# Optimization experiments

Hardware: AMD Instinct MI355X
Metric: run time of the kernel (lower is better)

Reference implementation:

```python
"""Hybrid bidirectional encoder trunk (Hymba-style parallel head groups), two layers, shared weights.

Each layer: x += W_out [DiffAttn(h) ; WindowGQA(h)],  h = RMSNorm(x)   (one combined input projection)
            x += W2 relu(W1 RMSNorm(x))^2
Final RMSNorm. T5 relative-position bias (32 bidirectional buckets, one table shared by all layers)
is added to every attention logit of both mixers.

Inputs : x_prompt (BATCH, SEQ, D_MODEL), x_sample (DEC_BATCH, DEC_SEQ, D_MODEL), weights.
Outputs: (y_prompt (BATCH, SEQ, D_MODEL), y_sample (DEC_BATCH, DEC_SEQ, D_MODEL)).
"""
import math
import jax, jax.numpy as jnp
from jax import lax
import numpy as np

D_MODEL = 2048
BATCH = 4
SEQ = 8192
DEPTH = 2
DEC_BATCH = 2
DEC_SEQ = 4096

HEAD_DIM = 128
N_DIFF_HEADS = 8
DIFF_QK_DIM = HEAD_DIM // 2
N_WIN_HEADS = 8
N_WIN_KV = 2
WIN_GROUP = N_WIN_HEADS // N_WIN_KV
WINDOW = 128
BLOCK = 128
N_BUCKETS = 32
MAX_DISTANCE = 128
D_FF = 4 * D_MODEL
EPS = 1e-6
NEG = -1e30
DIFF_WIDTH = N_DIFF_HEADS * HEAD_DIM
WIN_WIDTH = N_WIN_HEADS * HEAD_DIM
MIX_WIDTH = DIFF_WIDTH + WIN_WIDTH
WIN_KV_WIDTH = N_WIN_KV * HEAD_DIM
SPLITS = (DIFF_WIDTH, DIFF_WIDTH, DIFF_WIDTH, WIN_WIDTH, WIN_KV_WIDTH, WIN_KV_WIDTH)
IN_WIDTH = sum(SPLITS)
N_HEADS_TOTAL = N_DIFF_HEADS + N_WIN_HEADS


def rmsnorm(x, g):
    xf = x.astype(jnp.float32)
    y = xf * lax.rsqrt(jnp.mean(xf * xf, axis=-1, keepdims=True) + EPS) * g.astype(jnp.float32)
    return y.astype(x.dtype)


def t5_bucket(rel):
    nb = N_BUCKETS // 2
    ret = jnp.where(rel > 0, nb, 0)
    n = jnp.abs(rel)
    max_exact = nb // 2
    nf = jnp.maximum(n, 1).astype(jnp.float32)
    large = max_exact + (jnp.log(nf / max_exact) / math.log(MAX_DISTANCE / max_exact)
                         * (nb - max_exact)).astype(jnp.int32)
    large = jnp.minimum(large, nb - 1)
    return ret + jnp.where(n < max_exact, n, large)


def diff_attention(q, k, v, lam, lambda_init, subln_g, table):
    B, S = q.shape[0], q.shape[1]
    nblk = S // BLOCK
    scale = DIFF_QK_DIM ** -0.5
    k_pos = jnp.arange(S)
    qb = q.reshape(B, nblk, BLOCK, N_DIFF_HEADS, 2, DIFF_QK_DIM).transpose(1, 0, 2, 3, 4, 5)

    def one_block(args):
        qblk, n = args
        q_pos = n * BLOCK + jnp.arange(BLOCK)
        bias = table[t5_bucket(k_pos[None, :] - q_pos[:, None])]
        bias = bias.astype(jnp.float32).transpose(2, 0, 1)[:, None]
        s = jnp.einsum('bqhcd,bkhcd->bhcqk', qblk, k).astype(jnp.float32) * scale + bias
        p = jax.nn.softmax(s, axis=-1)
        w = p[:, :, 0] - lam * p[:, :, 1]
        return jnp.einsum('bhqk,bkhe->bqhe', w.astype(v.dtype), v)

    o = lax.map(one_block, (qb, jnp.arange(nblk)))
    o = o.transpose(1, 0, 2, 3, 4).reshape(B, S, N_DIFF_HEADS, HEAD_DIM)
    o = rmsnorm(o, subln_g) * (1.0 - lambda_init)
    return o.reshape(B, S, DIFF_WIDTH)


def window_attention(q, k, v, sink, table):
    B, S = q.shape[0], q.shape[1]
    nblk = S // BLOCK
    scale = HEAD_DIM ** -0.5
    qb = q.reshape(B, nblk, BLOCK, N_WIN_KV, WIN_GROUP, HEAD_DIM)

    def band(t):
        tp = jnp.pad(t, ((0, 0), (WINDOW, WINDOW), (0, 0), (0, 0)))
        tp = tp.reshape(B, nblk + 2, BLOCK, N_WIN_KV, HEAD_DIM)
        return jnp.concatenate([tp[:, :-2], tp[:, 1:-1], tp[:, 2:]], axis=2)

    kb, vb = band(k), band(v)
    rel = jnp.arange(3 * BLOCK)[None, :] - WINDOW - jnp.arange(BLOCK)[:, None]
    key_pos = jnp.arange(nblk)[:, None] * BLOCK + jnp.arange(3 * BLOCK)[None, :] - WINDOW
    mask = (jnp.abs(rel) <= WINDOW)[None] & ((key_pos >= 0) & (key_pos < S))[:, None, :]
    bias = table[t5_bucket(rel)].astype(jnp.float32)
    bias = bias.transpose(2, 0, 1).reshape(N_WIN_KV, WIN_GROUP, BLOCK, 3 * BLOCK)
    s = jnp.einsum('bnqkgd,bnjkd->bnkgqj', qb, kb).astype(jnp.float32) * scale + bias
    s = jnp.where(mask[None, :, None, None], s, NEG)
    sink_b = sink.astype(jnp.float32).reshape(N_WIN_KV, WIN_GROUP)[None, None, :, :, None, None]
    m = jnp.maximum(jnp.max(s, axis=-1, keepdims=True), sink_b)
    e = jnp.exp(s - m)
    p = e / (jnp.sum(e, axis=-1, keepdims=True) + jnp.exp(sink_b - m))
    o = jnp.einsum('bnkgqj,bnjkd->bnqkgd', p.astype(v.dtype), vb)
    return o.reshape(B, S, WIN_WIDTH)


def trunk(x, rel_bias, norm1_g, w_in, lambda_q1, lambda_k1, lambda_q2, lambda_k2,
          diff_subln_g, sink_logit, w_out, norm2_g, w_ff_in, w_ff_out, final_norm_g):
    B, S = x.shape[0], x.shape[1]
    table_a = rel_bias[:, :N_DIFF_HEADS]
    table_b = rel_bias[:, N_DIFF_HEADS:]
    cuts = [int(c) for c in np.cumsum(SPLITS)[:-1]]
    for l in range(DEPTH):
        lambda_init = 0.8 - 0.6 * math.exp(-0.3 * l)
        lam = (jnp.exp(jnp.sum(lambda_q1[l].astype(jnp.float32) * lambda_k1[l].astype(jnp.float32)))
               - jnp.exp(jnp.sum(lambda_q2[l].astype(jnp.float32) * lambda_k2[l].astype(jnp.float32)))
               + lambda_init)
        h = rmsnorm(x, norm1_g[l])
        proj = h @ w_in[l]
        qa, ka, va, qw, kw, vw = jnp.split(proj, cuts, axis=-1)
        qa = qa.reshape(B, S, N_DIFF_HEADS, 2, DIFF_QK_DIM)
        ka = ka.reshape(B, S, N_DIFF_HEADS, 2, DIFF_QK_DIM)
        va = va.reshape(B, S, N_DIFF_HEADS, HEAD_DIM)
        qw = qw.reshape(B, S, N_WIN_HEADS, HEAD_DIM)
        kw = kw.reshape(B, S, N_WIN_KV, HEAD_DIM)
        vw = vw.reshape(B, S, N_WIN_KV, HEAD_DIM)
        oa = diff_attention(qa, ka, va, lam, lambda_init, diff_subln_g[l], table_a)
        ow = window_attention(qw, kw, vw, sink_logit[l], table_b)
        x = x + jnp.concatenate([oa, ow], axis=-1) @ w_out[l]
        h2 = rmsnorm(x, norm2_g[l])
        x = x + jnp.square(jax.nn.relu(h2 @ w_ff_in[l])) @ w_ff_out[l]
    return rmsnorm(x, final_norm_g)


def setup_inputs(seed: int = 0) -> dict:
    key = jax.random.key(seed)
    ks = jax.random.split(key, 18)
    f32 = jnp.float32
    nrm = lambda k, shape, s: jax.random.normal(k, shape, f32) * s
    return {
        "x_prompt": nrm(ks[0], (BATCH, SEQ, D_MODEL), 1.0),
        "x_sample": nrm(ks[1], (DEC_BATCH, DEC_SEQ, D_MODEL), 1.0),
        "rel_bias": nrm(ks[2], (N_BUCKETS, N_HEADS_TOTAL), 0.5),
        "norm1_g": 1.0 + nrm(ks[3], (DEPTH, D_MODEL), 0.05),
        "w_in": nrm(ks[4], (DEPTH, D_MODEL, IN_WIDTH), D_MODEL ** -0.5),
        "lambda_q1": nrm(ks[5], (DEPTH, DIFF_QK_DIM), 0.1),
        "lambda_k1": nrm(ks[6], (DEPTH, DIFF_QK_DIM), 0.1),
        "lambda_q2": nrm(ks[7], (DEPTH, DIFF_QK_DIM), 0.1),
        "lambda_k2": nrm(ks[8], (DEPTH, DIFF_QK_DIM), 0.1),
        "diff_subln_g": 1.0 + nrm(ks[9], (DEPTH, HEAD_DIM), 0.05),
        "sink_logit": nrm(ks[10], (DEPTH, N_WIN_HEADS), 0.5),
        "w_out": nrm(ks[11], (DEPTH, MIX_WIDTH, D_MODEL), MIX_WIDTH ** -0.5),
        "norm2_g": 1.0 + nrm(ks[12], (DEPTH, D_MODEL), 0.05),
        "w_ff_in": nrm(ks[13], (DEPTH, D_MODEL, D_FF), D_MODEL ** -0.5),
        "w_ff_out": nrm(ks[14], (DEPTH, D_FF, D_MODEL), D_FF ** -0.5),
        "final_norm_g": 1.0 + nrm(ks[15], (D_MODEL,), 0.05),
    }


def reference(x_prompt, x_sample, rel_bias, norm1_g, w_in, lambda_q1, lambda_k1, lambda_q2,
              lambda_k2, diff_subln_g, sink_logit, w_out, norm2_g, w_ff_in, w_ff_out, final_norm_g):
    y_prompt = trunk(x_prompt, rel_bias, norm1_g, w_in, lambda_q1, lambda_k1, lambda_q2, lambda_k2,
                     diff_subln_g, sink_logit, w_out, norm2_g, w_ff_in, w_ff_out, final_norm_g)
    y_sample = trunk(x_sample, rel_bias, norm1_g, w_in, lambda_q1, lambda_k1, lambda_q2, lambda_k2,
                     diff_subln_g, sink_logit, w_out, norm2_g, w_ff_in, w_ff_out, final_norm_g)
    return (y_prompt, y_sample)
```

## Files before the change

kernel.hip:

```cpp
#include <hip/hip_runtime.h>
#include <hip/hip_bf16.h>
#include <hip/hip_cooperative_groups.h>
#include <cstdio>
#include <cstdint>
namespace cg = cooperative_groups;

#ifndef MK_MULTI
#define MK_MULTI 0
#endif


namespace pg8 {
#define PG8_LAS __attribute__((address_space(3)))
typedef unsigned short bf16_t;
typedef short bf16x8 __attribute__((ext_vector_type(8)));
typedef float f32x4 __attribute__((ext_vector_type(4)));
typedef unsigned u32x4 __attribute__((ext_vector_type(4)));
constexpr int BM = 256, BK = 64, HALF = 128, HTB = HALF * BK * 2  , STAGE_BYTES = 8 * HTB, NXCD = 8, WGM = 8;

__host__ __device__ __forceinline__ int lds_byte(int r, int c) { const int st = (r >> 4) * 2 + (c >> 5), rr = r & 15, cc = c & 31, ob = rr * 64 + cc * 2; return st * 1024 + (ob ^ (((ob >> 9) & 1) << 5)); }
__host__ __device__ __forceinline__ void stage_rc(int b, int& R, int& C) { const int st = b / 1024, sb = b % 1024, swz = sb ^ (((sb >> 9) & 1) << 5); R = (st >> 1) * 16 + swz / 64; C = (st & 1) * 32 + (swz % 64) / 2; }
__host__ __device__ __forceinline__ int perm32(int rho) { const int n = rho >> 4, i = rho & 15; return 8 * (i >> 2) + 4 * n + (i & 3); }

struct Unit { int pm, pn; };
// ... 239 lines not shown
  for (int r = 0; r < 16; ++r) p1[r] = fmaf(p1[r], Ce, off);
#pragma unroll
  for (int r = 0; r < 16; ++r) p0[r] = __builtin_amdgcn_exp2f(p0[r]);
}
__device__ __forceinline__ void finishSM(f32x16& p0, f32x16& p1, float alpha, float& l_reg, bf16x8& pa0, bf16x8& pa1, bf16x8& pa2, bf16x8& pa3) {
#pragma unroll
  for (int r = 0; r < 16; ++r) p1[r] = __builtin_amdgcn_exp2f(p1[r]);
  float ps = 0;
#pragma unroll
  for (int r = 0; r < 16; ++r) ps += p0[r];
#pragma unroll
  for (int r = 0; r < 16; ++r) ps += p1[r];
  { auto rr = __builtin_amdgcn_permlane32_swap(__float_as_uint(ps), __float_as_uint(ps), false, false);
    ps = __uint_as_float(rr[0]) + __uint_as_float(rr[1]); }
  l_reg = l_reg * alpha + ps;
#define PK4(P, BASE, OUT) do { unsigned a0 = cvtpk(P[BASE + 0], P[BASE + 1]), a1 = cvtpk(P[BASE + 2], P[BASE + 3]);   \
    unsigned b0 = cvtpk(P[BASE + 4], P[BASE + 5]), b1 = cvtpk(P[BASE + 6], P[BASE + 7]);                              \
    auto r0 = __builtin_amdgcn_permlane32_swap(a0, b0, false, false); auto r1 = __builtin_amdgcn_permlane32_swap(a1, b1, false, false); \
    u32x4 w = {r0[0], r1[0], r0[1], r1[1]}; OUT = *reinterpret_cast<bf16x8*>(&w); } while (0)
  PK4(p0, 0, pa0); PK4(p0, 8, pa1); PK4(p1, 0, pa2); PK4(p1, 8, pa3);
#undef PK4
}
__device__ __forceinline__ bf16x8 scale_bf16x8(bf16x8 v, float c) {
  u32x4 w = *reinterpret_cast<u32x4*>(&v), o;
#pragma unroll
  for (int i = 0; i < 4; ++i) { const float lo = __uint_as_float(w[i] << 16), hh = __uint_as_float(w[i] & 0xffff0000u); o[i] = cvtpk(lo * c, hh * c); }
  return *reinterpret_cast<bf16x8*>(&o);
}
template <int ND0> __device__ __forceinline__ void qkt(f32x16& p0, f32x16& p1, const char* Ks, const bf16x8* qr, int r32, int hi, int cboff, const f32x16& ci) {
#pragma unroll
  for (int d0 = 0; d0 < ND0; ++d0) { int cb = cboff + (d0 * 16 + hi * 8) * 2;
    bf16x8 b0 = *reinterpret_cast<const bf16x8*>(Ks + KSWZ(r32, cb));
    bf16x8 b1 = *reinterpret_cast<const bf16x8*>(Ks + KSWZ(32 + r32, cb));
    if (d0 == 0) { p0 = __builtin_amdgcn_mfma_f32_32x32x16_bf16(b0, qr[0], ci, 0, 0, 0); p1 = __builtin_amdgcn_mfma_f32_32x32x16_bf16(b1, qr[0], ci, 0, 0, 0); }
    else { p0 = __builtin_amdgcn_mfma_f32_32x32x16_bf16(b0, qr[d0], p0, 0, 0, 0); p1 = __builtin_amdgcn_mfma_f32_32x32x16_bf16(b1, qr[d0], p1, 0, 0, 0); } }
}
template <bool FIRST> __device__ __forceinline__ void partialSM2(f32x16& p0, f32x16& p1, float& m_ref, f32x16& negm, float& alpha) {
  float pmax = max3f(p0[0], p0[1], p1[0]), pmb = max3f(p0[2], p0[3], p1[1]);
  pmax = max3f(pmax, p1[2], p1[3]);
#pragma unroll
  for (int r = 4; r < 16; r += 4) { pmax = max3f(pmax, p0[r], p0[r + 1]); pmb = max3f(pmb, p0[r + 2], p0[r + 3]); pmax = max3f(pmax, p1[r], p1[r + 1]); pmb = max3f(pmb, p1[r + 2], p1[r + 3]); }
  pmax = max3f(pmax, pmb, pmb);
  { auto rr = __builtin_amdgcn_permlane32_swap(__float_as_uint(pmax), __float_as_uint(pmax), false, false);
    pmax = fmaxf(__uint_as_float(rr[0]), __uint_as_float(rr[1])); }
  alpha = 1.f;
  if (FIRST || !__builtin_expect(__all(pmax <= THR), 1)) {
    const float dl = FIRST ? pmax : fmaxf(pmax, 0.f); m_ref += dl; if (!FIRST) alpha = __builtin_amdgcn_exp2f(-dl);
#pragma unroll
    for (int r = 0; r < 16; ++r) { p0[r] -= dl; p1[r] -= dl; negm[r] -= dl; }
  }
#pragma unroll
  for (int r = 0; r < 16; ++r) p0[r] = __builtin_amdgcn_exp2f(p0[r]);
}
__device__ __forceinline__ int v_st(int k, int c) { const int kk = (k & ~0xC) | ((k & 4) << 1) | ((k & 8) >> 1); return ((kk >> 3) * 4 + (c >> 5)) * 512 + ((kk & 7) * 32 + (c & 31)) * 2; }
__device__ __forceinline__ int v_rd_base(int lane) { return ((lane & 3) << 3) | (((lane >> 2) & 3) << 6) | (((lane >> 4) & 1) << 5) | (((lane >> 5) & 1) << 8); }
constexpr int v_rd_off(int d0, int ks, int half) { return d0 * 512 + ks * 4096 + half * 2048; }
template <int OFF> __device__ __forceinline__ s16x4 tr_read(int vb) {
  s16x4 r; asm volatile("ds_read_b64_tr_b16 %0, %1 offset:%2" : "=&v"(r) : "v"(vb), "i"(OFF) : "memory"); return r;
}
#define VRD8(D0, L0, H0, L1, H1, L2, H2, L3, H3) do { L0 = tr_read<v_rd_off(D0, 0, 0)>(vb); H0 = tr_read<v_rd_off(D0, 0, 1)>(vb); L1 = tr_read<v_rd_off(D0, 1, 0)>(vb); H1 = tr_read<v_rd_off(D0, 1, 1)>(vb); \
    L2 = tr_read<v_rd_off(D0, 2, 0)>(vb); H2 = tr_read<v_rd_off(D0, 2, 1)>(vb); L3 = tr_read<v_rd_off(D0, 3, 0)>(vb); H3 = tr_read<v_rd_off(D0, 3, 1)>(vb); } while (0)
#define PK(L, H) (bf16x8){L[0], L[1], L[2], L[3], H[0], H[1], H[2], H[3]}
#define MMA4(OD, L0, H0, L1, H1, L2, H2, L3, H3) do { OD = __builtin_amdgcn_mfma_f32_32x32x16_bf16(pa0, PK(L0, H0), OD, 0, 0, 0); OD = __builtin_amdgcn_mfma_f32_32x32x16_bf16(pa1, PK(L1, H1), OD, 0, 0, 0); \
    OD = __builtin_amdgcn_mfma_f32_32x32x16_bf16(pa2, PK(L2, H2), OD, 0, 0, 0); OD = __builtin_amdgcn_mfma_f32_32x32x16_bf16(pa3, PK(L3, H3), OD, 0, 0, 0); } while (0)
__device__ __forceinline__ void pv_d0(f32x16* o, int vb, bf16x8 pa0, bf16x8 pa1, bf16x8 pa2, bf16x8 pa3) {
  s16x4 a0, a1, a2, a3, a4, a5, a6, a7, b0, b1, b2, b3, b4, b5, b6, b7;
  VRD8(0, a0, a1, a2, a3, a4, a5, a6, a7);
  VRD8(1, b0, b1, b2, b3, b4, b5, b6, b7);
  asm volatile("s_waitcnt lgkmcnt(8)" ::: "memory"); SBAR();
  MMA4(o[0], a0, a1, a2, a3, a4, a5, a6, a7); SBAR();
  VRD8(2, a0, a1, a2, a3, a4, a5, a6, a7);
  asm volatile("s_waitcnt lgkmcnt(8)" ::: "memory"); SBAR();
  MMA4(o[1], b0, b1, b2, b3, b4, b5, b6, b7); SBAR();
  VRD8(3, b0, b1, b2, b3, b4, b5, b6, b7);
  asm volatile("s_waitcnt lgkmcnt(8)" ::: "memory"); SBAR();
  MMA4(o[2], a0, a1, a2, a3, a4, a5, a6, a7); SBAR();
  asm volatile("s_waitcnt lgkmcnt(0)" ::: "memory"); SBAR();
  MMA4(o[3], b0, b1, b2, b3, b4, b5, b6, b7);
}
__device__ __forceinline__ void pv_partial(f32x16* o, int vb, bf16x8 pa0, bf16x8 pa1, bf16x8 pa2, bf16x8 pa3, f32x16& p0, f32x16& p1, float& m_ref, f32x16& negm, float& alpha) {
  s16x4 a0, a1, a2, a3, a4, a5, a6, a7, b0, b1, b2, b3, b4, b5, b6, b7;
  VRD8(0, a0, a1, a2, a3, a4, a5, a6, a7);
  VRD8(1, b0, b1, b2, b3, b4, b5, b6, b7);
  asm volatile("s_waitcnt lgkmcnt(8)" ::: "memory"); SBAR();
  MMA4(o[0], a0, a1, a2, a3, a4, a5, a6, a7);
  float pmax = max3f(p0[0], p0[1], p1[0]), pmb = max3f(p0[2], p0[3], p1[1]);
  pmax = max3f(pmax, p1[2], p1[3]);
#pragma unroll
  for (int r = 4; r < 16; r += 4) { pmax = max3f(pmax, p0[r], p0[r + 1]); pmb = max3f(pmb, p0[r + 2], p0[r + 3]); pmax = max3f(pmax, p1[r], p1[r + 1]); pmb = max3f(pmb, p1[r + 2], p1[r + 3]); }
  pmax = max3f(pmax, pmb, pmb);
  SBAR();
  VRD8(2, a0, a1, a2, a3, a4, a5, a6, a7);
  asm volatile("s_waitcnt lgkmcnt(8)" ::: "memory"); SBAR();
  MMA4(o[1], b0, b1, b2, b3, b4, b5, b6, b7);
  { auto rr = __builtin_amdgcn_permlane32_swap(__float_as_uint(pmax), __float_as_uint(pmax), false, false);
    pmax = fmaxf(__uint_as_float(rr[0]), __uint_as_float(rr[1])); }
  alpha = 1.f;
  if (!__builtin_expect(__all(pmax <= THR), 1)) {
    const float dl = fmaxf(pmax, 0.f); m_ref += dl; alpha = __builtin_amdgcn_exp2f(-dl);
#pragma unroll
    for (int r = 0; r < 16; ++r) { p0[r] -= dl; p1[r] -= dl; negm[r] -= dl; }
  }
  SBAR();
  VRD8(3, b0, b1, b2, b3, b4, b5, b6, b7);
  asm volatile("s_waitcnt lgkmcnt(8)" ::: "memory"); SBAR();
  MMA4(o[2], a0, a1, a2, a3, a4, a5, a6, a7);
#pragma unroll
  for (int r = 0; r < 8; ++r) p0[r] = __builtin_amdgcn_exp2f(p0[r]);
  SBAR();
  asm volatile("s_waitcnt lgkmcnt(0)" ::: "memory"); SBAR();
  MMA4(o[3], b0, b1, b2, b3, b4, b5, b6, b7);
#pragma unroll
  for (int r = 8; r < 16; ++r) p0[r] = __builtin_amdgcn_exp2f(p0[r]);
}
#undef VRD8
#undef PK
#undef MMA4

template <int MODE, int ORD>
__device__ __forceinline__ void attn_unit(const bf16* __restrict__ Qb, const bf16* __restrict__ Kh, const bf16* __restrict__ Vh, bf16* __restrict__ Ob,
                                          int qpos0, int kbeg, int NT, const float* __restrict__ tabsrc, float sinkv, float lam, float oscale,
                                          const float* __restrict__ subg, char* lds) {
  constexpr int ND0 = MODE == 0 ? 4 : 8;
  const float C = (MODE == 0 ? 0.125f : 0.08838834764831845f) * LOG2E;
  int tid_ = threadIdx.x; asm volatile("" : "+v"(tid_));
  const int tid = tid_, wid = __builtin_amdgcn_readfirstlane(tid >> 6), lane = tid & 63; int r32 = lane & 31, hi = lane >> 5;
  const int wq = MODE == 0 ? (wid & 3) : wid, cst = MODE == 0 ? (wid >> 2) : 0;
  char* V_lds = lds + OFF_V; char* K_lds = lds + OFF_K;
  float* wsf = (float*)(lds + OFF_WS) + wid * 64; float* li_l = wsf; float* al_l = wsf + 32;
  float* tab = (float*)(lds + OFF_TAB);
  __syncthreads();
  if (wid >= 4) __builtin_amdgcn_s_setprio(1);
  if (tid < 257) tab[tid] = tabsrc[t5_bucket(tid - 128) * 16] * LOG2E;
  float m_reg = MODE == 0 ? 0.f : sinkv * LOG2E, l_reg = MODE == 0 ? 0.f : 1.f;
  f32x16 o[4] = {}; bf16x8 qr[ND0];
  const bf16* Qw = Qb + (long)(wq * 32 + r32) * LDP + cst * 64 + hi * 8;
#pragma unroll
  for (int d0 = 0; d0 < ND0; ++d0) qr[d0] = scale_bf16x8(ld8(Qw + d0 * 16), C);
  const int qpos = qpos0 + wq * 32 + r32;
  const int qw0 = qpos0 + wq * 32;
  const int cboff = cst * 128;
  int sr = tid >> 4, sc = (tid & 15) * 8, vst0 = v_st(sr, sc), vst1 = v_st(32 + sr, sc);
  int vb0 = (int)(uintptr_t)V_lds + v_rd_base(lane);
  const bf16* Kg = Kh + (long)kbeg * LDP; const bf16* Vg = Vh + (long)kbeg * LDP;
  struct { bf16x8 vs0, vs1, ks0, ks1; } sr_[1];
#define SLOAD(i, k0) do { sr_[i].vs0 = ld8(&Vg[(long)((k0) + sr) * LDP + sc]); sr_[i].vs1 = ld8(&Vg[(long)((k0) + 32 + sr) * LDP + sc]); \
    sr_[i].ks0 = ld8(&Kg[(long)((k0) + sr) * LDP + sc]); sr_[i].ks1 = ld8(&Kg[(long)((k0) + 32 + sr) * LDP + sc]); } while (0)
#define SWRITE(off, i) do { *(bf16x8*)(V_lds + (off) + vst0) = sr_[i].vs0;          \
    *(bf16x8*)(V_lds + (off) + vst1) = sr_[i].vs1; int kc = sc * 2;               \
    *(bf16x8*)(K_lds + (off) + KSWZ(sr, kc)) = sr_[i].ks0;                       \
    *(bf16x8*)(K_lds + (off) + KSWZ(32 + sr, kc)) = sr_[i].ks1; } while (0)
#define SWAIT() asm volatile("s_waitcnt vmcnt(0)" ::: "memory")
#define RESC(a) do { if (__any((a) < 1.f)) { if (hi == 0) al_l[r32] = (a); asm volatile("s_waitcnt lgkmcnt(0)" ::: "memory"); \
    _Pragma("unroll") for (int d = 0; d < 4; ++d) _Pragma("unroll") for (int r = 0; r < 16; ++r) o[d][r] *= al_l[crow(r, hi)]; } } while (0)
  float bL, bR, be_cur = 0.f; f32x16 negm;
#pragma unroll
  for (int r = 0; r < 16; ++r) negm[r] = -m_reg;
#define TCLS(t) const int k0_ = kbeg + (t) * KVBLK; const int rmax_ = k0_ + 63 - qw0, rmin_ = k0_ - qw0 - 31; const bool near_ = (MODE == 1) || (rmax_ > -128 && rmin_ < 128)
#define SETBE(t) do { TCLS(t); const float bt_ = near_ ? 0.f : ((rmax_ <= -128) ? bL : bR); \
    if (bt_ != be_cur) { const float d_ = bt_ - be_cur; _Pragma("unroll") for (int r = 0; r < 16; ++r) negm[r] += d_; be_cur = bt_; } } while (0)
#define BIAS(P0, P1, t) do { TCLS(t); (void)rmin_; (void)rmax_; \
    if (near_) { asm volatile("" ::: "memory");     \
      const int base_ = k0_ - qpos + 128 + 4 * hi; \
      _Pragma("unroll") for (int r = 0; r < 16; ++r) { const int i0 = base_ + (r & 3) + 8 * (r >> 2), i1 = i0 + 32; \
        const int c0 = i0 < 0 ? 0 : (i0 > 256 ? 256 : i0), c1 = i1 < 0 ? 0 : (i1 > 256 ? 256 : i1); \
        const float t0 = P0[r] + tab[c0], t1 = P1[r] + tab[c1]; \
        if (MODE == 1) { P0[r] = (i0 == c0) ? t0 : NEGB; P1[r] = (i1 == c1) ? t1 : NEGB; } else { P0[r] = t0; P1[r] = t1; } } \
      asm volatile("" ::: "memory"); } } while (0)
  f32x16 pA0, pA1, pB0, pB1; float alA, alB; bf16x8 pa0, pa1, pa2, pa3;
  constexpr int SE = 0, SO = 0;
  SLOAD(SE, 0); asm volatile("s_waitcnt vmcnt(0)" ::: "memory"); SWRITE(0, SE); __syncthreads();
  bL = tab[0]; bR = tab[256];
  SETBE(0); qkt<ND0>(pA0, pA1, K_lds, qr, r32, hi, cboff, negm); BIAS(pA0, pA1, 0); partialSM2<MODE == 0>(pA0, pA1, m_reg, negm, alA);
  SLOAD(SO, KVBLK);
  SWAIT(); SWRITE(SLOT, SO); __syncthreads();
  int op = 0, oc = SLOT, on = 2 * SLOT;
#define ROT() do { const int t_ = op; op = oc; oc = on; on = t_; } while (0)
#define TILE_STEP1(PN0, PN1, ALN, PO0, PO1, ALO, TN, LOADS) do { \
      SBAR(); finishSM(PO0, PO1, ALO, l_reg, pa0, pa1, pa2, pa3); SBAR(); LOADS; SETBE(TN); SBAR(); qkt<ND0>(PN0, PN1, K_lds + oc, qr, r32, hi, cboff, negm); SBAR(); \
      BIAS(PN0, PN1, TN); partialSM2<false>(PN0, PN1, m_reg, negm, ALN); SBAR(); pv_d0(o, vb0 + op, pa0, pa1, pa2, pa3); } while (0)
#define MAIN_LOOP(TS) do { \
  for (int j = 1; j + 1 < NT; j += 2) { \
    TS(pB0, pB1, alB, pA0, pA1, alA, j, SLOAD(SO, (j + 1) * KVBLK)); \
    SWAIT(); SWRITE(on, SE); RESC(alB); __syncthreads(); ROT(); \
    TS(pA0, pA1, alA, pB0, pB1, alB, j + 1, SLOAD(SE, (j + 2) * KVBLK)); \
    SWAIT(); SWRITE(on, SO); RESC(alA); __syncthreads(); ROT(); \
  } \
  TS(pB0, pB1, alB, pA0, pA1, alA, NT - 1, (void)0); } while (0)
#define TILE_STEPX(PN0, PN1, ALN, PO0, PO1, ALO, TN, LOADS) do { \
      SBAR(); LOADS; SETBE(TN); SBAR(); qkt<ND0>(PN0, PN1, K_lds + oc, qr, r32, hi, cboff, negm); finishSM(PO0, PO1, ALO, l_reg, pa0, pa1, pa2, pa3); SBAR(); \
      BIAS(PN0, PN1, TN); SBAR(); pv_partial(o, vb0 + op, pa0, pa1, pa2, pa3, PN0, PN1, m_reg, negm, ALN); } while (0)
  MAIN_LOOP(TILE_STEPX);
#undef MAIN_LOOP
#undef TILE_STEPX
#undef TILE_STEP1
#undef SETBE
#undef TCLS
  RESC(alB);
  finishSM(pB0, pB1, alB, l_reg, pa0, pa1, pa2, pa3); SBAR();
  pv_d0(o, vb0 + oc, pa0, pa1, pa2, pa3);
#undef ROT
  if (hi == 0) li_l[r32] = l_reg; asm volatile("s_waitcnt lgkmcnt(0)" ::: "memory");
  float rli[16];
#pragma unroll
  for (int r = 0; r < 16; ++r) rli[r] = __builtin_amdgcn_rcpf(li_l[crow(r, hi)]);
  if (MODE == 1) {
    bf16* Ow = Ob + (long)(wq * 32) * LDO;
#pragma unroll
    for (int r = 0; r < 16; ++r) { const int orow = crow(r, hi);
#pragma unroll
      for (int d0 = 0; d0 < 4; ++d0) { __hip_bfloat16 bv = __float2bfloat16(o[d0][r] * rli[r]); Ow[(long)orow * LDO + d0 * 32 + r32] = *reinterpret_cast<bf16*>(&bv); } }
  } else {
    __syncthreads();
    float* X = (float*)lds + wq * 4096;
    if (cst == 1) {
#pragma unroll
      for (int r = 0; r < 16; ++r) { const int orow = crow(r, hi);
#pragma unroll
        for (int d0 = 0; d0 < 4; ++d0) X[orow * 128 + d0 * 32 + r32] = o[d0][r] * rli[r]; }
    }
    __syncthreads();
    if (cst == 0) {
      float ssq[16];
#pragma unroll
      for (int r = 0; r < 16; ++r) { const int orow = crow(r, hi); float s = 0.f;
#pragma unroll
        for (int d0 = 0; d0 < 4; ++d0) { const float v = o[d0][r] * rli[r] - lam * X[orow * 128 + d0 * 32 + r32]; o[d0][r] = v; s = fmaf(v, v, s); }
        ssq[r] = s; }
#pragma unroll
      for (int r = 0; r < 16; ++r) {
#pragma unroll
        for (int off = 1; off < 32; off <<= 1) ssq[r] += __shfl_xor(ssq[r], off);
      }
      float gg[4];
#pragma unroll
      for (int d0 = 0; d0 < 4; ++d0) gg[d0] = subg[d0 * 32 + r32] * oscale;
      bf16* Ow = Ob + (long)(wq * 32) * LDO;
#pragma unroll
      for (int r = 0; r < 16; ++r) { const int orow = crow(r, hi); const float rs = __builtin_amdgcn_rsqf(ssq[r] * (1.f / 128.f) + 1e-6f);
#pragma unroll
        for (int d0 = 0; d0 < 4; ++d0) { __hip_bfloat16 bv = __float2bfloat16(o[d0][r] * rs * gg[d0]); Ow[(long)orow * LDO + d0 * 32 + r32] = *reinterpret_cast<bf16*>(&bv); } }
    }
  }
  __builtin_amdgcn_s_setprio(0);
#undef SLOAD
#undef SWRITE
#undef SWAIT
#undef RESC
#undef BIAS
}
#undef SBAR
}

#define LAS __attribute__((address_space(3)))
typedef unsigned short bf16;
typedef unsigned v4u __attribute__((ext_vector_type(4)));
typedef float f32x4 __attribute__((ext_vector_type(4)));
constexpr int NWAVES = 8;
constexpr int DM = 2048, SEQ_P = 8192, NB_P = 4, SEQ_S = 4096, NB_S = 2, DEPTH = 2, DFF = 8192, INW = 4608;
constexpr int M_P = NB_P * SEQ_P, M_S = NB_S * SEQ_S, M = M_P + M_S;
constexpr size_t MiB = 1u << 20;
constexpr size_t WS_WIN = 1 * MiB;
constexpr size_t WS_WOUT = WS_WIN + (size_t)DEPTH * INW * DM * 2;
constexpr size_t WS_WF1 = WS_WOUT + (size_t)DEPTH * DM * DM * 2;
constexpr size_t WS_WF2 = WS_WF1 + (size_t)DEPTH * DFF * DM * 2;
constexpr size_t WS_XN = WS_WF2 + (size_t)DEPTH * DM * DFF * 2;
constexpr size_t WS_H = WS_XN + (size_t)M * DM * 2;
constexpr size_t WS_PROJ = WS_H;
constexpr size_t WS_ATT = WS_PROJ + (size_t)M * INW * 2;
constexpr size_t WS_END = WS_H + (size_t)M * DFF * 2;
static_assert(WS_ATT + (size_t)M * DM * 2 <= WS_END, "overlay");
constexpr int LDS_BYTES = 147456;
static_assert(att::ATT_LDS <= 131072, "attention LDS");

__device__ __forceinline__ unsigned f2bf(float f) { unsigned u = __builtin_bit_cast(unsigned, f); return (u + 0x7fffu + ((u >> 16) & 1u)) >> 16; }
__device__ __forceinline__ unsigned pk2(float lo, float hi) { return f2bf(lo) | (f2bf(hi) << 16); }
__device__ __forceinline__ float wave_sum(float v) {
#pragma unroll
    for (int o = 1; o < 64; o <<= 1) v += __shfl_xor(v, o);
    return v;
}
__device__ __forceinline__ void transpose_item(const float* W, int K, int N, bf16* WT, LAS float* scr, int item, int lane) {
    const int nblk = N / 32, kb = item / nblk, nb = item % nblk, k0 = 64 * kb, n0 = 32 * nb;
#pragma unroll 16
    for (int i = 0; i < 32; ++i) { const int kk = 2 * i + (lane >> 5); scr[kk * 33 + (lane & 31)] = W[(size_t)(k0 + kk) * N + n0 + (lane & 31)]; }
    asm volatile("s_waitcnt lgkmcnt(0)" ::: "memory");
    const int c = lane & 7;
#pragma unroll
    for (int j = 0; j < 4; ++j) { const int n = (lane >> 3) + 8 * j; const LAS float* s = scr + (8 * c) * 33 + n;
        v4u o; o.x = pk2(s[0 * 33], s[1 * 33]); o.y = pk2(s[2 * 33], s[3 * 33]); o.z = pk2(s[4 * 33], s[5 * 33]); o.w = pk2(s[6 * 33], s[7 * 33]);
        *(v4u*)(WT + (size_t)(n0 + n) * K + k0 + 8 * c) = o; }
    asm volatile("s_waitcnt lgkmcnt(0)" ::: "memory");
}
__device__ __forceinline__ float xg_row_bf16(const float* xrow, const float* g, bf16* orow, int lane) {
    const f32x4* xr = (const f32x4*)xrow + lane; const f32x4* gr = (const f32x4*)g + lane;
    f32x4 v[8]; float s = 0.f;
#pragma unroll
    for (int j = 0; j < 8; ++j) { v[j] = xr[64 * j]; s += (v[j].x * v[j].x + v[j].y * v[j].y) + (v[j].z * v[j].z + v[j].w * v[j].w); }
    unsigned long long* o8 = (unsigned long long*)orow + lane;
#pragma unroll
    for (int j = 0; j < 8; ++j) { const f32x4 gg = gr[64 * j]; o8[64 * j] = (unsigned long long)pk2(v[j].x * gg.x, v[j].y * gg.y) | ((unsigned long long)pk2(v[j].z * gg.z, v[j].w * gg.w) << 32); }
    return wave_sum(s);
}
struct Args { const float* in[16]; float* out; unsigned char* ws; int ph_lo, ph_hi; };
constexpr int N_PHASES = 2 + 5 * DEPTH;
constexpr size_t WS_SSQ = 0;

__global__ void __launch_bounds__(NWAVES * 64, 2) mega_fwd(Args args) {
    extern __shared__ __attribute__((aligned(16))) unsigned char lds[];
    cg::grid_group grid = cg::this_grid();
    const int tid = threadIdx.x, wave = __builtin_amdgcn_readfirstlane(tid >> 6); int lane = tid & 63;
#define LAUNDER() asm volatile("v_mbcnt_lo_u32_b32 %0, -1, 0\n\tv_mbcnt_hi_u32_b32 %0, -1, %0" : "=v"(lane))
    const int G = gridDim.x, bx = blockIdx.x;
    const int vcu = (G % 8 == 0) ? (bx % 8) * (G / 8) + bx / 8 : bx;
    const int gw = vcu * NWAVES + wave, NGW = G * NWAVES;
    unsigned char* ws = args.ws;
    const float* x_prompt = args.in[0]; const float* x_sample = args.in[1]; const float* rel_bias = args.in[2];
    const float* norm1_g = args.in[3]; const float* w_in = args.in[4];
    const float* lq1 = args.in[5]; const float* lk1 = args.in[6]; const float* lq2 = args.in[7]; const float* lk2 = args.in[8];
    const float* subln_g = args.in[9]; const float* sink = args.in[10]; const float* w_out = args.in[11]; const float* norm2_g = args.in[12];
    const float* w_f1 = args.in[13]; const float* w_f2 = args.in[14]; const float* fin_g = args.in[15];
    float* out = args.out;
    bf16* Win_t = (bf16*)(ws + WS_WIN); bf16* Wout_t = (bf16*)(ws + WS_WOUT); bf16* Wf1_t = (bf16*)(ws + WS_WF1); bf16* Wf2_t = (bf16*)(ws + WS_WF2);
    float* SSQ = (float*)(ws + WS_SSQ);
    bf16* XN = (bf16*)(ws + WS_XN); bf16* HB = (bf16*)(ws + WS_H); bf16* PROJ = (bf16*)(ws + WS_PROJ); bf16* ATT = (bf16*)(ws + WS_ATT);
    const int lo = args.ph_lo, hi = args.ph_hi;
#define IN(k) (lo <= (k) && (k) < hi)
#define SEAM(k) do { if (IN(k) && IN((k) + 1)) grid.sync(); } while (0)

    if (IN(0)) {
        LAUNDER();
        LAS float* scr = (LAS float*)((LAS unsigned char*)lds + wave * 16384);
        constexpr int I_IN = (DM / 64) * (INW / 32), I_OUT = (DM / 64) * (DM / 32), I_F1 = (DM / 64) * (DFF / 32), I_F2 = (DFF / 64) * (DM / 32);
        constexpr int I_L = I_IN + I_OUT + I_F1 + I_F2;
        for (int it = gw; it < DEPTH * I_L; it += NGW) {
            const int l = it / I_L; int r = it % I_L;
            if (r < I_IN) { transpose_item(w_in + (size_t)l * DM * INW, DM, INW, Win_t + (size_t)l * INW * DM, scr, r, lane); continue; } r -= I_IN;
            if (r < I_OUT) { transpose_item(w_out + (size_t)l * DM * DM, DM, DM, Wout_t + (size_t)l * DM * DM, scr, r, lane); continue; } r -= I_OUT;
            if (r < I_F1) { transpose_item(w_f1 + (size_t)l * DM * DFF, DM, DFF, Wf1_t + (size_t)l * DFF * DM, scr, r, lane); continue; } r -= I_F1;
            transpose_item(w_f2 + (size_t)l * DFF * DM, DFF, DM, Wf2_t + (size_t)l * DM * DFF, scr, r, lane);
        }
        for (int i = (vcu * NWAVES * 64 + tid); i < 4 * M; i += G * NWAVES * 64) SSQ[M + i] = 0.f;
        for (int m = gw; m < M; m += NGW) { const float* xr = m < M_P ? x_prompt + (size_t)m * DM : x_sample + (size_t)(m - M_P) * DM; const float sq = xg_row_bf16(xr, norm1_g, XN + (size_t)m * DM, lane); if (lane == 0) SSQ[m] = sq; }
    }
    SEAM(0);
#pragma unroll
    for (int l = 0; l < DEPTH; ++l) {
        const int pb = 1 + 5 * l;
        if (IN(pb)) {
            pg8::Gemm g{XN, Win_t + (size_t)l * INW * DM, M, INW, DM}; pg8::StaticOrder S; S.init(M, INW, G, bx);
            pg8::EpiBf16<0> E{PROJ, INW, SSQ + (size_t)(2 * l) * M};
            pg8::gemm_phase<pg8::EpiBf16<0>, pg8::StaticOrder, true, true>((LAS unsigned char*)lds, g, S, E);
        }
        SEAM(pb);
        if (IN(pb + 1)) {
            LAUNDER();
            const float lambda_init = l == 0 ? 0.2f : (l == 1 ? 0.35550906758f : 0.8f - 0.6f * expf(-0.3f * (float)l));
            float d1 = lq1[l * 64 + lane] * lk1[l * 64 + lane], d2 = lq2[l * 64 + lane] * lk2[l * 64 + lane];
            d1 = wave_sum(d1); d2 = wave_sum(d2);
            const float lam = __uint_as_float(__builtin_amdgcn_readfirstlane(__float_as_uint(expf(d1) - expf(d2) + lambda_init)));
            const float oscl = __uint_as_float(__builtin_amdgcn_readfirstlane(__float_as_uint(1.f - lambda_init)));
#pragma unroll 1
            for (int U = vcu; U < 2560; U += G) {
                int pair, qb, S; size_t row0;
                if (U < 2048) { const int r = U >> 8, v = U & 255, x = v >> 5, cu = v & 31; pair = x * 4 + (r >> 1); qb = (r & 1) * 32 + cu; S = SEQ_P; row0 = (size_t)(pair >> 3) * SEQ_P; }
                else { const int U2 = U - 2048; const int r = U2 >> 8, v = U2 & 255, x = v >> 5, cu = v & 31; pair = x * 2 + r; qb = cu; S = SEQ_S; row0 = (size_t)M_P + (size_t)(pair >> 3) * SEQ_S; }
                const int h = pair & 7;
                if (false) att::attn_unit<0, 0>(PROJ + (row0 + qb * 128) * INW + h * 128, PROJ + row0 * INW + 1024 + h * 128, PROJ + row0 * INW + 2048 + h * 128,
                                  ATT + (row0 + qb * 128) * DM + h * 128, qb * 128, 0, S / 64, rel_bias + h, 0.f, lam, oscl, subln_g + l * 128, (char*)lds);
                else att::attn_unit<0, 1>(PROJ + (row0 + qb * 128) * INW + h * 128, PROJ + row0 * INW + 1024 + h * 128, PROJ + row0 * INW + 2048 + h * 128,
                                  ATT + (row0 + qb * 128) * DM + h * 128, qb * 128, 0, S / 64, rel_bias + h, 0.f, lam, oscl, subln_g + l * 128, (char*)lds);
            }
#pragma unroll 1
            for (int U3 = vcu; U3 < 1280; U3 += G) {
                const int r = U3 >> 8, v = U3 & 255; const int w = v * 5 + r; const int rbk = w >> 3, hq = w & 7, kvh = hq >> 2;
                const size_t grow = (size_t)rbk * 256;
                const bool isP = grow < (size_t)M_P; const int S = isP ? SEQ_P : SEQ_S;
                const size_t row0 = isP ? (grow / SEQ_P) * SEQ_P : (size_t)M_P + ((grow - M_P) / SEQ_S) * SEQ_S;
                const int q0 = (int)(grow - row0);
                const int kb = q0 - 128 < 0 ? 0 : q0 - 128, ke = q0 + 384 > S ? S : q0 + 384;
                if (false) att::attn_unit<1, 0>(PROJ + grow * INW + 3072 + hq * 128, PROJ + row0 * INW + 4096 + kvh * 128, PROJ + row0 * INW + 4352 + kvh * 128,
                                  ATT + grow * DM + 1024 + hq * 128, q0, kb, (ke - kb) / 64, rel_bias + 8 + hq, sink[l * 8 + hq], 0.f, 1.f, nullptr, (char*)lds);
                else att::attn_unit<1, 1>(PROJ + grow * INW + 3072 + hq * 128, PROJ + row0 * INW + 4096 + kvh * 128, PROJ + row0 * INW + 4352 + kvh * 128,
                                  ATT + grow * DM + 1024 + hq * 128, q0, kb, (ke - kb) / 64, rel_bias + 8 + hq, sink[l * 8 + hq], 0.f, 1.f, nullptr, (char*)lds);
            }
            __syncthreads();
        }
        SEAM(pb + 1);
        if (IN(pb + 2)) {
            pg8::Gemm g{ATT, Wout_t + (size_t)l * DM * DM, M, DM, DM}; pg8::StaticOrder S; S.init(M, DM, G, bx);
            pg8::EpiResF32 E{l == 0 ? x_prompt : out, l == 0 ? x_sample : out + (size_t)M_P * DM, M_P, out, XN, norm2_g + l * DM, SSQ + (size_t)(2 * l + 1) * M, nullptr};
            pg8::gemm_phase<pg8::EpiResF32, pg8::StaticOrder, true, true>((LAS unsigned char*)lds, g, S, E);
        }
        SEAM(pb + 2);
        if (IN(pb + 3)) {
            pg8::Gemm g{XN, Wf1_t + (size_t)l * DFF * DM, M, DFF, DM}; pg8::StaticOrder S; S.init(M, DFF, G, bx);
            pg8::EpiBf16<1> E{HB, DFF, nullptr};
            pg8::gemm_phase<pg8::EpiBf16<1>, pg8::StaticOrder, true, true>((LAS unsigned char*)lds, g, S, E);
        }
        SEAM(pb + 3);
        if (IN(pb + 4)) {
            pg8::Gemm g{HB, Wf2_t + (size_t)l * DM * DFF, M, DM, DFF}; pg8::StaticOrder S; S.init(M, DM, G, bx);
            pg8::EpiResF32 E{out, out + (size_t)M_P * DM, M_P, out, l + 1 < DEPTH ? XN : nullptr, l + 1 < DEPTH ? norm1_g + (l + 1) * DM : fin_g, SSQ + (size_t)(2 * l + 2) * M, SSQ + (size_t)(2 * l + 1) * M};
            pg8::gemm_phase<pg8::EpiResF32, pg8::StaticOrder, true, true>((LAS unsigned char*)lds, g, S, E);
        }
        SEAM(pb + 4);
    }
    if (IN(1 + 5 * DEPTH)) {
        LAUNDER();
        const float* sq = SSQ + (size_t)(2 * DEPTH) * M;
        for (int m = gw; m < M; m += NGW) { f32x4* xr = (f32x4*)(out + (size_t)m * DM) + lane; const f32x4* gr = (const f32x4*)fin_g + lane; const float rs = 1.f / sqrtf(sq[m] * (1.f / DM) + 1e-6f);
#pragma unroll
            for (int j = 0; j < 8; ++j) xr[64 * j] = xr[64 * j] * rs * gr[64 * j]; }
    }
#undef IN
#undef SEAM
}

extern "C" void kernel_launch(void* const* d_in, const int* in_sizes, int n_in, void* d_out, int out_size, void* d_ws, size_t ws_size, hipStream_t stream) {
    static int grid = 0;
    if (grid == 0) {
        if (n_in != 16 || in_sizes[0] != M_P * DM || in_sizes[1] != M_S * DM || out_size != M * DM || ws_size < WS_END) {
            fprintf(stderr, "kernel_launch: shape/workspace mismatch: n_in %d in0 %d in1 %d out %d ws %zu (need %zu)\n", n_in, n_in > 0 ? in_sizes[0] : -1, n_in > 1 ? in_sizes[1] : -1, out_size, ws_size, (size_t)WS_END);
            grid = -1; return; }
        int dev = 0, cus = 0, per_cu = 0;
        hipGetDevice(&dev); hipDeviceGetAttribute(&cus, hipDeviceAttributeMultiprocessorCount, dev);
        if (hipFuncSetAttribute((const void*)mega_fwd, hipFuncAttributeMaxDynamicSharedMemorySize, LDS_BYTES) != hipSuccess) { fprintf(stderr, "kernel_launch: hipFuncSetAttribute failed\n"); grid = -1; return; }
        if (hipOccupancyMaxActiveBlocksPerMultiprocessor(&per_cu, (const void*)mega_fwd, NWAVES * 64, LDS_BYTES) != hipSuccess || per_cu < 1) { fprintf(stderr, "kernel_launch: occupancy query gave %d\n", per_cu); per_cu = 1; }
        (void)hipGetLastError();
        grid = cus * per_cu;
    }
    if (grid < 0) return;
    Args a{};
    for (int i = 0; i < 16; ++i) a.in[i] = (const float*)d_in[i];
    a.out = (float*)d_out; a.ws = (unsigned char*)d_ws;
#if MK_MULTI
    for (int p = 0; p < N_PHASES; ++p) { a.ph_lo = p; a.ph_hi = p + 1; void* kargs[] = {&a};
        hipError_t e = hipLaunchCooperativeKernel((const void*)mega_fwd, dim3(grid), dim3(NWAVES * 64), kargs, LDS_BYTES, stream);
        if (e != hipSuccess) { fprintf(stderr, "kernel_launch: launch %d failed: %s (grid %d)\n", p, hipGetErrorString(e), grid); break; } }
#else
    a.ph_lo = 0; a.ph_hi = N_PHASES; void* kargs[] = {&a};
    hipError_t e = hipLaunchCooperativeKernel((const void*)mega_fwd, dim3(grid), dim3(NWAVES * 64), kargs, LDS_BYTES, stream);
    if (e != hipSuccess) fprintf(stderr, "kernel_launch: cooperative launch failed: %s (grid %d)\n", hipGetErrorString(e), grid);
#endif
}
```

Before: 12.00 ms.

## Replace cooperative grid.sync with hierarchical per-XCD atomic barrier

Adds a two-level grid barrier. Blocks first count arrivals on a per-XCD counter, then one leader per XCD arrives at a top-level counter. This replaces cooperative-groups grid.sync at every phase seam except the first, with the aim of cutting cross-die atomic traffic and barrier latency. The barrier state is memset in the workspace before each launch, and the spins have a timeout that aborts the wait. The risks are correctness hazards if the memory fences are insufficient, possible workspace overlap at the chosen offset, and the extra memset on every call.

```diff
diff --git a/kernel.hip b/kernel.hip
--- a/kernel.hip
+++ b/kernel.hip
@@ -565,8 +565,76 @@
     for (int j = 0; j < 8; ++j) { const f32x4 gg = gr[64 * j]; o8[64 * j] = (unsigned long long)pk2(v[j].x * gg.x, v[j].y * gg.y) | ((unsigned long long)pk2(v[j].z * gg.z, v[j].w * gg.w) << 32); }
     return wave_sum(s);
 }
+#define XB_TMO      128
+#define XB_XCNT(j)  (256  + 64 * (j))
+#define XB_XSUB(j)  (1280 + 64 * (j))
+#define XB_XGEN(j)  (2304 + 64 * (j))
+#define XB_TOP      3328
+#define XB_TOPGEN   3392
+#define XCD_BAR_WORDS 3456
+#define XB_SPIN_CAP (1u << 18)
+
+__device__ __forceinline__ unsigned xb_ld(unsigned* p)              { return __hip_atomic_load(p, __ATOMIC_RELAXED, __HIP_MEMORY_SCOPE_AGENT); }
+__device__ __forceinline__ unsigned xb_add(unsigned* p, unsigned v) { return __hip_atomic_fetch_add(p, v, __ATOMIC_RELAXED, __HIP_MEMORY_SCOPE_AGENT); }
+__device__ __forceinline__ unsigned xb_xcc_id() { return (unsigned)__builtin_amdgcn_s_getreg((3 << 11) | 20) & 0xFu; }
+#define XB_SPIN(cond, bar) do { unsigned _sp = 0; while (cond) { __builtin_amdgcn_s_sleep(1); \
+    if ((++_sp & 255u) == 0u) { if (xb_ld(&(bar)[XB_TMO])) break; if (_sp > XB_SPIN_CAP) { atomicAdd(&(bar)[XB_TMO], 1u); break; } } } } while (0)
+
+struct XcdBarrier {
+    unsigned* bar; unsigned x;
+    volatile LAS unsigned* st;
+};
+
+__device__ __forceinline__ XcdBarrier xcd_barrier_post(unsigned* bar, volatile LAS unsigned* st) {
+    XcdBarrier b; b.bar = bar; b.x = xb_xcc_id(); b.st = st;
+    if (threadIdx.x == 0) (void)xb_add(&bar[XB_XCNT(b.x)], 1u);
+    return b;
+}
+__device__ __forceinline__ void xcd_barrier_complete(unsigned* bar, unsigned x, unsigned& nloc, unsigned& nx) {
+    const unsigned G = gridDim.x * gridDim.y * gridDim.z;
+    unsigned sum, cnt, mine, sp = 0u;
+    for (;;) {
+        sum = 0u; cnt = 0u; mine = 0u;
+#pragma unroll
+        for (unsigned j = 0; j < 16; ++j) { const unsigned c = xb_ld(&bar[XB_XCNT(j)]); sum += c; cnt += (c > 0u) ? 1u : 0u; mine = (j == x) ? c : mine; }
+        if (sum == G) break;
+        __builtin_amdgcn_s_sleep(1);
+        if ((++sp & 255u) == 0u) { if (xb_ld(&bar[XB_TMO])) break; if (sp > XB_SPIN_CAP) { atomicAdd(&bar[XB_TMO], 1u); break; } }
+    }
+    nloc = mine > 0u ? mine : 1u; nx = cnt > 0u ? cnt : 1u;
+}
+
+__device__ __forceinline__ void xcd_barrier(const XcdBarrier& b) {
+    asm volatile("s_waitcnt vmcnt(0)" ::: "memory");
+    __syncthreads();
+    if (threadIdx.x == 0) {
+        unsigned* bar = b.bar;
+        __builtin_amdgcn_s_waitcnt(0);
+        unsigned nloc = b.st[0], nx = b.st[1];
+        if (nloc == 0u) { xcd_barrier_complete(bar, b.x, nloc, nx); b.st[0] = nloc; b.st[1] = nx; }
+        const unsigned old = xb_add(&bar[XB_XSUB(b.x)], 1u);
+        const unsigned gen = old / nloc;
+        if (old + 1u == (gen + 1u) * nloc) {
+            __builtin_amdgcn_fence(__ATOMIC_RELEASE, "agent");
+            asm volatile("s_waitcnt vmcnt(0)" ::: "memory");
+            const unsigned og = xb_add(&bar[XB_TOP], 1u);
+            const unsigned tg = og / nx;
+            if (og + 1u == (tg + 1u) * nx) xb_add(&bar[XB_TOPGEN], 1u);
+            else XB_SPIN(xb_ld(&bar[XB_TOPGEN]) == tg, bar);
+            __builtin_amdgcn_fence(__ATOMIC_ACQUIRE, "agent");
+            xb_add(&bar[XB_XGEN(b.x)], 1u);
+            asm volatile("s_waitcnt vmcnt(0)" ::: "memory");
+        } else {
+            XB_SPIN(xb_ld(&bar[XB_XGEN(b.x)]) == gen, bar);
+            __builtin_amdgcn_fence(__ATOMIC_ACQUIRE, "agent");
+            asm volatile("s_waitcnt vmcnt(0)" ::: "memory");
+        }
+    }
+    __syncthreads();
+}
 struct Args { const float* in[16]; float* out; unsigned char* ws; int ph_lo, ph_hi; };
 constexpr int N_PHASES = 2 + 5 * DEPTH;
+constexpr size_t WS_BAR = 900 * 1024;
 constexpr size_t WS_SSQ = 0;
 
 __global__ void __launch_bounds__(NWAVES * 64, 2) mega_fwd(Args args) {
@@ -588,8 +656,12 @@
     float* SSQ = (float*)(ws + WS_SSQ);
     bf16* XN = (bf16*)(ws + WS_XN); bf16* HB = (bf16*)(ws + WS_H); bf16* PROJ = (bf16*)(ws + WS_PROJ); bf16* ATT = (bf16*)(ws + WS_ATT);
     const int lo = args.ph_lo, hi = args.ph_hi;
+    volatile LAS unsigned* xst = (volatile LAS unsigned*)((LAS unsigned char*)lds + LDS_BYTES - 64);
+    if (threadIdx.x < 16) xst[threadIdx.x] = 0u;
+    __syncthreads();
+    (void)xcd_barrier_post((unsigned*)(ws + WS_BAR), xst);
 #define IN(k) (lo <= (k) && (k) < hi)
-#define SEAM(k) do { if (IN(k) && IN((k) + 1)) grid.sync(); } while (0)
+#define SEAM(k) do { if (IN(k) && IN((k) + 1)) { if ((k) == 0) grid.sync(); else { XcdBarrier xb_; xb_.bar = (unsigned*)(args.ws + WS_BAR); xb_.x = xb_xcc_id(); xb_.st = (volatile LAS unsigned*)((LAS unsigned char*)lds + LDS_BYTES - 64); xcd_barrier(xb_); } } } while (0)
 
     if (IN(0)) {
         LAUNDER();
@@ -694,6 +766,7 @@
         grid = cus * per_cu;
     }
     if (grid < 0) return;
+    if (hipMemsetAsync((char*)d_ws + WS_BAR, 0, XCD_BAR_WORDS * 4, stream) != hipSuccess) { fprintf(stderr, "kernel_launch: hipMemsetAsync failed\n"); return; }
     Args a{};
     for (int i = 0; i < 16; ++i) a.in[i] = (const float*)d_in[i];
     a.out = (float*)d_out; a.ws = (unsigned char*)d_ws;
```

Result: no change. 11.94 ms (-0.5%).
